# Kernel tuning notes

Hardware: AMD Instinct MI355X
Metric: run time of the kernel (lower is better)

## Reference

```python
"""Hybrid parallel-branch decoder layer (Griffin-style gated merge of two attention mixers).

One layer: x (BATCH, SEQ, D_MODEL) -> pre-RMSNorm -> ONE combined input projection whose
columns are partitioned among
  branch A: multi-head latent attention (DeepSeek-V3 MLA: low-rank q / kv latents, decoupled
            shared rotary key, per-head QK-RMSNorm, dense causal softmax),
  branch B: DSA-style sparse attention (lightning indexer I[t,s] = sum_h w[t,h] relu(q_idx[t,h].k_idx[s]),
            top-k admissible keys per query gathered, MQA with a shared key/value head, per-head
            QK-RMSNorm, T5 learned relative-position bias),
  SiLU gate paths of each branch's width, and per-channel sigmoid merge gates (one per branch).
Each branch output is SiLU-gated, projected to D_MODEL, merged by the sigmoid gates, passed through
the single output projection and added to the residual stream.
Inputs: x (BATCH, SEQ, D_MODEL) f32, positions (BATCH, SEQ) int32 (increasing along SEQ).
Output: (BATCH, SEQ, D_MODEL).
"""
import math
import jax, jax.numpy as jnp
from jax import lax
import numpy as np

D_MODEL = 4096
BATCH = 8
SEQ = 2048
DEPTH = 1

H_A = 16
QK_NOPE = 128
QK_ROPE = 64
QK_DIM_A = QK_NOPE + QK_ROPE
V_DIM_A = 128
Q_LORA = 1024
KV_LORA = 512
ROPE_THETA = 10000.0
H_B = 16
HEAD_DIM_B = 128
IDX_HEADS = 32
IDX_DIM = 64
TOPK_MAX = 256
N_BUCKETS = 32
MAX_DISTANCE = 128
Q_BLOCK = 128
EPS = 1e-6

WIDTH_A = H_A * V_DIM_A
WIDTH_B = H_B * HEAD_DIM_B

COL_SIZES = [
    Q_LORA,
    KV_LORA,
    QK_ROPE,
    H_B * HEAD_DIM_B,
    HEAD_DIM_B,
    HEAD_DIM_B,
    IDX_HEADS * IDX_DIM,
    IDX_DIM,
    IDX_HEADS,
    WIDTH_A,
    WIDTH_B,
    D_MODEL,
    D_MODEL,
]
IN_COLS = int(sum(COL_SIZES))
SPLIT_POINTS = [int(v) for v in np.cumsum(COL_SIZES)[:-1]]


def rmsnorm(x, g):
    xf = x.astype(jnp.float32)
    y = xf * lax.rsqrt(jnp.mean(xf * xf, axis=-1, keepdims=True) + EPS)
    return (y * g.astype(jnp.float32)).astype(x.dtype)


def apply_rope(x, pos):
    half = x.shape[-1] // 2
    inv = ROPE_THETA ** (-jnp.arange(half, dtype=jnp.float32) / half)
    ang = pos.astype(jnp.float32)[:, :, None, None] * inv
    cos, sin = jnp.cos(ang), jnp.sin(ang)
    x1 = x[..., :half].astype(jnp.float32)
    x2 = x[..., half:].astype(jnp.float32)
    return jnp.concatenate([x1 * cos - x2 * sin, x1 * sin + x2 * cos], axis=-1).astype(x.dtype)


def t5_bucket(dist):
    max_exact = N_BUCKETS // 2
    n = jnp.maximum(dist, 0)
    nf = jnp.maximum(n, 1).astype(jnp.float32)
    large = max_exact + (jnp.log(nf / max_exact) / math.log(MAX_DISTANCE / max_exact)
                         * (N_BUCKETS - max_exact)).astype(jnp.int32)
    large = jnp.minimum(large, N_BUCKETS - 1)
    return jnp.where(n < max_exact, n, large)


def to_blocks(a):
    b, l = a.shape[0], a.shape[1]
    a = a.reshape((b, l // Q_BLOCK, Q_BLOCK) + a.shape[2:])
    return jnp.moveaxis(a, 1, 0)


def from_blocks(a):
    a = jnp.moveaxis(a, 0, 1)
    return a.reshape((a.shape[0], a.shape[1] * a.shape[2]) + a.shape[3:])


def causal_dense_attention(q, k, v, pos, scale):
    def one(args):
        qi, pi = args
        s = jnp.einsum('bqhd,bshd->bhqs', qi, k, preferred_element_type=jnp.float32) * scale
        mask = pi[:, None, :, None] >= pos[:, None, None, :]
        s = jnp.where(mask, s, -jnp.inf)
        p = jax.nn.softmax(s, axis=-1).astype(v.dtype)
        return jnp.einsum('bhqs,bshd->bqhd', p, v)
    out = lax.map(one, (to_blocks(q), to_blocks(pos)))
    return from_blocks(out)


def indexed_sparse_attention(q, k, v, q_idx, k_idx, w_idx, pos, t5_bias, scale):
    n_keys = k.shape[1]
    topk = min(TOPK_MAX, n_keys // 4)
    gather = jax.vmap(lambda table, idx: table[idx])

    def one(args):
        qi, qxi, wi, pi = args
        logits = jnp.einsum('bqhd,bsd->bqsh', qxi, k_idx, preferred_element_type=jnp.float32)
        score = jnp.einsum('bqsh,bqh->bqs', jax.nn.relu(logits), wi.astype(jnp.float32))
        admissible = pi[:, :, None] >= pos[:, None, :]
        score = jnp.where(admissible, score, -jnp.inf)
        _, sel = lax.top_k(score, topk)
        kg = gather(k, sel)
        vg = gather(v, sel)
        dist = pi[:, :, None] - gather(pos, sel)
        bias = t5_bias[t5_bucket(dist)].astype(jnp.float32)
        s = jnp.einsum('bqhd,bqkd->bqhk', qi, kg, preferred_element_type=jnp.float32) * scale
        s = s + jnp.swapaxes(bias, -1, -2)
        s = jnp.where((dist >= 0)[:, :, None, :], s, -jnp.inf)
        p = jax.nn.softmax(s, axis=-1).astype(vg.dtype)
        return jnp.einsum('bqhk,bqkd->bqhd', p, vg)

    out = lax.map(one, (to_blocks(q), to_blocks(q_idx), to_blocks(w_idx), to_blocks(pos)))
    return from_blocks(out)


def setup_inputs(seed: int = 0) -> dict:
    key = jax.random.key(seed)
    ks = jax.random.split(key, 20)
    f32 = jnp.float32
    nrm = lambda k, shape, fan: jax.random.normal(k, shape, f32) * (fan ** -0.5)
    gain = lambda k, n: 1.0 + 0.05 * jax.random.normal(k, (n,), f32)
    x = jax.random.normal(ks[0], (BATCH, SEQ, D_MODEL), f32)
    offset = jax.random.randint(ks[1], (BATCH, 1), 0, 1024, dtype=jnp.int32)
    positions = offset + jnp.arange(SEQ, dtype=jnp.int32)[None, :]
    return {
        "x": x,
        "positions": positions,
        "g_pre": gain(ks[2], D_MODEL),
        "w_in": nrm(ks[3], (D_MODEL, IN_COLS), D_MODEL),
        "g_q_lat": gain(ks[4], Q_LORA),
        "g_kv_lat": gain(ks[5], KV_LORA),
        "w_uq": nrm(ks[6], (Q_LORA, H_A * QK_DIM_A), Q_LORA),
        "w_ukv": nrm(ks[7], (KV_LORA, H_A * (QK_NOPE + V_DIM_A)), KV_LORA),
        "g_qn_a": gain(ks[8], QK_DIM_A),
        "g_kn_a": gain(ks[9], QK_DIM_A),
        "g_qn_b": gain(ks[10], HEAD_DIM_B),
        "g_kn_b": gain(ks[11], HEAD_DIM_B),
        "t5_bias": 0.5 * jax.random.normal(ks[12], (N_BUCKETS, H_B), f32),
        "p_a": nrm(ks[13], (WIDTH_A, D_MODEL), WIDTH_A),
        "p_b": nrm(ks[14], (WIDTH_B, D_MODEL), WIDTH_B),
        "w_o": nrm(ks[15], (D_MODEL, D_MODEL), D_MODEL),
    }


def reference(x, positions, g_pre, w_in, g_q_lat, g_kv_lat, w_uq, w_ukv, g_qn_a, g_kn_a,
              g_qn_b, g_kn_b, t5_bias, p_a, p_b, w_o):
    b, l, _ = x.shape
    h = x
    for _layer in range(DEPTH):
        hn = rmsnorm(h, g_pre)
        proj = hn @ w_in
        (cq, ckv, k_rope, q_b, k_b, v_b, q_idx, k_idx, w_idx,
         gate_a, gate_b, merge_a, merge_b) = jnp.split(proj, SPLIT_POINTS, axis=-1)

        q_a = (rmsnorm(cq, g_q_lat) @ w_uq).reshape(b, l, H_A, QK_DIM_A)
        kv = (rmsnorm(ckv, g_kv_lat) @ w_ukv).reshape(b, l, H_A, QK_NOPE + V_DIM_A)
        k_nope, v_a = kv[..., :QK_NOPE], kv[..., QK_NOPE:]
        k_r = jnp.broadcast_to(k_rope[:, :, None, :], (b, l, H_A, QK_ROPE))
        k_a = jnp.concatenate([k_nope, k_r], axis=-1)
        q_a = rmsnorm(q_a, g_qn_a)
        k_a = rmsnorm(k_a, g_kn_a)
        q_a = jnp.concatenate([q_a[..., :QK_NOPE], apply_rope(q_a[..., QK_NOPE:], positions)], -1)
        k_a = jnp.concatenate([k_a[..., :QK_NOPE], apply_rope(k_a[..., QK_NOPE:], positions)], -1)
        o_a = causal_dense_attention(q_a, k_a, v_a, positions, QK_DIM_A ** -0.5)
        o_a = o_a.reshape(b, l, WIDTH_A) * jax.nn.silu(gate_a)

        q_bh = rmsnorm(q_b.reshape(b, l, H_B, HEAD_DIM_B), g_qn_b)
        k_bh = rmsnorm(k_b, g_kn_b)
        q_ix = q_idx.reshape(b, l, IDX_HEADS, IDX_DIM)
        w_ix = w_idx * (IDX_HEADS ** -0.5)
        o_b = indexed_sparse_attention(q_bh, k_bh, v_b, q_ix, k_idx, w_ix, positions,
                                       t5_bias, HEAD_DIM_B ** -0.5)
        o_b = o_b.reshape(b, l, WIDTH_B) * jax.nn.silu(gate_b)

        merged = jax.nn.sigmoid(merge_a) * (o_a @ p_a) + jax.nn.sigmoid(merge_b) * (o_b @ p_b)
        h = h + merged @ w_o
    return h
```

## Files before the change

kernel.hip:

```cpp
#include <hip/hip_runtime.h>
#include <hip/hip_cooperative_groups.h>
#include <cstdio>
#include <cstdint>
namespace cg = cooperative_groups;

#ifndef MK_MULTI
#define MK_MULTI 0
#endif

#ifndef MK_DUP
#define MK_DUP -1
#endif
#define LAS __attribute__((address_space(3)))
#define DI __device__ __forceinline__
typedef unsigned short bf16_t;
typedef short bf16x8 __attribute__((ext_vector_type(8)));
typedef short s16x4 __attribute__((ext_vector_type(4)));
typedef float f32x4 __attribute__((ext_vector_type(4)));
typedef float f32x16 __attribute__((ext_vector_type(16)));
typedef unsigned u32x4 __attribute__((ext_vector_type(4)));
typedef unsigned u32x2 __attribute__((ext_vector_type(2)));
typedef int i32x4 __attribute__((ext_vector_type(4)));
typedef __bf16 bf16v2 __attribute__((ext_vector_type(2)));
typedef float f32v2 __attribute__((ext_vector_type(2)));
// ... 324 lines not shown
            const unsigned tg = og / nx;
            if (og + 1u == (tg + 1u) * nx) xb_add(&bar[XB_TOPGEN], 1u);
            else XB_SPIN(xb_ld(&bar[XB_TOPGEN]) == tg, bar);
            __builtin_amdgcn_fence(__ATOMIC_ACQUIRE, "agent");
            xb_add(&bar[XB_XGEN(b.x)], 1u);
            asm volatile("s_waitcnt vmcnt(0)" ::: "memory");
        } else {
            XB_SPIN(xb_ld(&bar[XB_XGEN(b.x)]) == gen, bar);
            __builtin_amdgcn_fence(__ATOMIC_ACQUIRE, "agent");
            asm volatile("s_waitcnt vmcnt(0)" ::: "memory");
        }
    }
    __syncthreads();
}


struct Args {
    const float* x; const int* pos; const float* g_pre; const float* w_in; const float* g_q_lat; const float* g_kv_lat; const float* w_uq; const float* w_ukv;
    const float* g_qn_a; const float* g_kn_a; const float* g_qn_b; const float* g_kn_b; const float* t5; const float* p_a; const float* p_b; const float* w_o;
    float* out; unsigned char* ws; int ph_lo, ph_hi;
};

DI void p0_transpose_item(const float* W, int N, const float* gk, bf16_t* WT, int ldk, int koff, LAS float* scr, int item, int lane) {
    const int nblk = (N + 63) / 64, kb = item / nblk, nb = item % nblk, k0 = 64 * kb, n0 = 64 * nb;
    const bool nv = (n0 + lane) < N;
    const float* wp = W + (size_t)k0 * N + n0 + (nv ? lane : 0);
    float wv_[64];
#pragma unroll
    for (int i = 0; i < 64; ++i) wv_[i] = wp[(size_t)i * N];
#pragma unroll
    for (int i = 0; i < 64; ++i) { float v = nv ? wv_[i] : 0.f; if (gk) v *= gk[k0 + i]; scr[i * 65 + lane] = v; }
    asm volatile("s_waitcnt lgkmcnt(0)" ::: "memory");
    const int c = lane & 7;
#pragma unroll
    for (int j = 0; j < 8; ++j) { const int n = (lane >> 3) + 8 * j; const LAS float* s = scr + (8 * c) * 65 + n;
        u32x4 o; o.x = pk2(s[0 * 65], s[1 * 65]); o.y = pk2(s[2 * 65], s[3 * 65]); o.z = pk2(s[4 * 65], s[5 * 65]); o.w = pk2(s[6 * 65], s[7 * 65]);
        if (n0 + n < N) *(u32x4*)(WT + (size_t)(n0 + n) * ldk + koff + k0 + 8 * c) = o; }
    asm volatile("s_waitcnt lgkmcnt(0)" ::: "memory");
}
DI void p0_prologue(const Args& a, LAS unsigned char* lds, int G) {
    const int tid = threadIdx.x, lane = tid & 63, wave = tid >> 6;
    LAS float* scr = (LAS float*)(lds + wave * 16640);
    const int gw = blockIdx.x * NWAVES + wave, NGW = G * NWAVES;
    bf16_t* WIN_T = (bf16_t*)(a.ws + WS_WIN_T); bf16_t* WUQ_T = (bf16_t*)(a.ws + WS_WUQ_T); bf16_t* WUKV_T = (bf16_t*)(a.ws + WS_WUKV_T);
    bf16_t* PCAT_T = (bf16_t*)(a.ws + WS_PCAT_T); bf16_t* WO_T = (bf16_t*)(a.ws + WS_WO_T); bf16_t* HN = (bf16_t*)(a.ws + WS_HN);
    constexpr int I_IN = (DM / 64) * ((NCOLS + 63) / 64), I_UQ = (1024 / 64) * (3072 / 64), I_UKV = (512 / 64) * (4096 / 64), I_P = (2048 / 64) * (4096 / 64), I_O = (4096 / 64) * (4096 / 64);
    constexpr int NITEMS = I_IN + I_UQ + I_UKV + 2 * I_P + I_O;
    for (int it = gw; it < NITEMS; it += NGW) {
        int r = it;
        if (r < I_IN) { p0_transpose_item(a.w_in, NCOLS, nullptr, WIN_T, DM, 0, scr, r, lane); continue; } r -= I_IN;
        if (r < I_UQ) { p0_transpose_item(a.w_uq, 3072, a.g_q_lat, WUQ_T, 1024, 0, scr, r, lane); continue; } r -= I_UQ;
        if (r < I_UKV) { p0_transpose_item(a.w_ukv, 4096, a.g_kv_lat, WUKV_T, 512, 0, scr, r, lane); continue; } r -= I_UKV;
        if (r < I_P) { p0_transpose_item(a.p_a, 4096, nullptr, PCAT_T, 4096, 0, scr, r, lane); continue; } r -= I_P;
        if (r < I_P) { p0_transpose_item(a.p_b, 4096, nullptr, PCAT_T, 4096, 2048, scr, r, lane); continue; } r -= I_P;
        p0_transpose_item(a.w_o, 4096, nullptr, WO_T, 4096, 0, scr, r, lane);
    }
    { u32x4* z = (u32x4*)(WIN_T + (size_t)NCOLS * DM); const int n16 = (LDP - NCOLS) * DM * 2 / 16;
      for (int i = blockIdx.x * NTHREADS + tid; i < n16; i += G * NTHREADS) z[i] = (u32x4){0u, 0u, 0u, 0u}; }
    for (int m = gw; m < M; m += NGW) {
        const f32x4* xr = (const f32x4*)(a.x + (size_t)m * DM) + lane; const f32x4* gr = (const f32x4*)a.g_pre + lane;
        f32x4 v[16]; float s = 0.f;
#pragma unroll
        for (int j = 0; j < 16; ++j) { v[j] = xr[64 * j]; s += (v[j].x * v[j].x + v[j].y * v[j].y) + (v[j].z * v[j].z + v[j].w * v[j].w); }
        const float rs = rsqrtf(wave_sum(s) * (1.f / DM) + EPS);
        u32x2* o8 = (u32x2*)(HN + (size_t)m * DM) + lane;
#pragma unroll
        for (int j = 0; j < 16; ++j) { const f32x4 g = gr[64 * j]; u32x2 w; w.x = pk2(v[j].x * rs * g.x, v[j].y * rs * g.y); w.y = pk2(v[j].z * rs * g.z, v[j].w * rs * g.w); o8[64 * j] = w; }
    }
}

DI void p3_prep(const Args& a, LAS unsigned char* lds, int G) {
    const int tid = threadIdx.x, lane = tid & 63, wave = tid >> 6, hl = lane & 31, hh = lane >> 5;
    const bf16_t* PROJ = (const bf16_t*)(a.ws + WS_PROJ); const bf16_t* QRAW = (const bf16_t*)(a.ws + WS_WIN_T); const bf16_t* KVRAW = (const bf16_t*)(a.ws + WS_HN);
    bf16_t* QA = (bf16_t*)((unsigned char*)a.out + DO_QA); bf16_t* KA = (bf16_t*)((unsigned char*)a.out + DO_KA); bf16_t* VAT = (bf16_t*)((unsigned char*)a.out + DO_VAT);
    bf16_t* QB = (bf16_t*)(a.ws + WS_QB); bf16_t* KBn = (bf16_t*)(a.ws + WS_KB); bf16_t* VBT = (bf16_t*)(a.ws + WS_VBT); bf16_t* KIDX = (bf16_t*)(a.ws + WS_KIDX);
    LAS unsigned short* tile0 = (LAS unsigned short*)lds;
    LAS float* rskv = (LAS float*)(lds + 81920);
    const f32x4 gqa = *(const f32x4*)(a.g_qn_a + 4 * hl); const float gqa1 = a.g_qn_a[128 + hl], gqa2 = a.g_qn_a[160 + hl];
    const f32x4 gka = *(const f32x4*)(a.g_kn_a + 4 * hl); const float gka1 = a.g_kn_a[128 + hl], gka2 = a.g_kn_a[160 + hl];
    const f32x4 gqb = *(const f32x4*)(a.g_qn_b + 4 * hl); const f32x4 gkb = *(const f32x4*)(a.g_kn_b + 4 * hl);
    const float inv_freq = exp2f(-(float)hl * 0.41524101186092029f);
    for (int tl0 = blockIdx.x; tl0 < M / 64; tl0 += G) {
        const int m0 = tl0 * 64;
#pragma unroll 1
        for (int i = 0; i < 8; ++i) {
            const int tl = wave * 8 + i, m = m0 + tl, b = m / L, l = m % L;
            const bf16_t* pr = PROJ + (size_t)m * LDP;
            const u32x4 c0 = *(const u32x4*)(pr + C_CQ + lane * 16), c1 = *(const u32x4*)(pr + C_CQ + lane * 16 + 8), c2 = *(const u32x4*)(pr + C_CKV + lane * 8);
            const int posm = a.pos[m];
            const unsigned short kr1u = pr[C_KROPE + hl], kr2u = pr[C_KROPE + 32 + hl];
            const u32x2 wkb = *(const u32x2*)(pr + C_KB + 4 * hl);
            u32x2 wki = (u32x2){0u, 0u}; if (lane < 16) wki = *(const u32x2*)(pr + C_KIDX + 4 * lane);
            u32x2 wqa[8], wka[8], wqb[8]; unsigned short q1u[8], q2u[8];
#pragma unroll
            for (int hp = 0; hp < 8; ++hp) { const int head = 2 * hp + hh;
                const bf16_t* sq = QRAW + (size_t)m * 3072 + head * 192; const bf16_t* sk = KVRAW + (size_t)m * 4096 + head * 256;
                wqa[hp] = *(const u32x2*)(sq + 4 * hl); q1u[hp] = sq[128 + hl]; q2u[hp] = sq[160 + hl];
                wka[hp] = *(const u32x2*)(sk + 4 * hl); wqb[hp] = *(const u32x2*)(pr + C_QB + head * 128 + 4 * hl); }
            __builtin_amdgcn_sched_barrier(0);
            const float rs_q = rsqrtf(wave_sum(sumsq8(c0) + sumsq8(c1)) * (1.f / 1024.f) + EPS);
            const float rs_kv = rsqrtf(wave_sum(sumsq8(c2)) * (1.f / 512.f) + EPS);
            if (lane == 0) rskv[tl] = rs_kv;
            const float ang = (float)posm * inv_freq;
            double tt = (double)ang * 0.15915494309189535; tt -= floor(tt); const float frac = (float)tt;
            const float cs = __builtin_amdgcn_cosf(frac), sn = __builtin_amdgcn_sinf(frac);
            const float kr1 = bf2f(kr1u), kr2 = bf2f(kr2u);
#pragma unroll
            for (int hp = 0; hp < 8; ++hp) {
                const int head = 2 * hp + hh;
                {
                    const u32x2 w = wqa[hp];
                    const float x0 = lo16(w.x) * rs_q, x1 = hi16(w.x) * rs_q, x2 = lo16(w.y) * rs_q, x3 = hi16(w.y) * rs_q;
                    const float r1 = bf2f(q1u[hp]) * rs_q, r2 = bf2f(q2u[hp]) * rs_q;
                    const float ss = half_sum((x0 * x0 + x1 * x1) + (x2 * x2 + x3 * x3) + (r1 * r1 + r2 * r2));
                    const float ri = rsqrtf(ss * (1.f / 192.f) + EPS);
                    const float y1 = r1 * ri * gqa1, y2 = r2 * ri * gqa2;
                    const float o1 = (y1 * cs - y2 * sn) * QSA, o2 = (y1 * sn + y2 * cs) * QSA;
                    bf16_t* dst = QA + ((size_t)(b * 16 + head) * L + l) * 192;
                    u32x2 o; o.x = pk2(x0 * ri * gqa.x * QSA, x1 * ri * gqa.y * QSA); o.y = pk2(x2 * ri * gqa.z * QSA, x3 * ri * gqa.w * QSA);
                    *(u32x2*)(dst + 4 * hl) = o; dst[128 + hl] = (bf16_t)(pk2(o1, 0.f) & 0xffffu); dst[160 + hl] = (bf16_t)(pk2(o2, 0.f) & 0xffffu);
                }
                {
                    const u32x2 w = wka[hp];
                    const float x0 = lo16(w.x) * rs_kv, x1 = hi16(w.x) * rs_kv, x2 = lo16(w.y) * rs_kv, x3 = hi16(w.y) * rs_kv;
                    const float ss = half_sum((x0 * x0 + x1 * x1) + (x2 * x2 + x3 * x3) + (kr1 * kr1 + kr2 * kr2));
                    const float ri = rsqrtf(ss * (1.f / 192.f) + EPS);
                    const float y1 = kr1 * ri * gka1, y2 = kr2 * ri * gka2;
                    const float o1 = y1 * cs - y2 * sn, o2 = y1 * sn + y2 * cs;
                    bf16_t* dst = KA + ((size_t)(b * 16 + head) * L + l) * 192;
                    u32x2 o; o.x = pk2(x0 * ri * gka.x, x1 * ri * gka.y); o.y = pk2(x2 * ri * gka.z, x3 * ri * gka.w);
                    *(u32x2*)(dst + 4 * hl) = o; dst[128 + hl] = (bf16_t)(pk2(o1, 0.f) & 0xffffu); dst[160 + hl] = (bf16_t)(pk2(o2, 0.f) & 0xffffu);
                }
                {
                    const u32x2 w = wqb[hp];
                    const float x0 = lo16(w.x), x1 = hi16(w.x), x2 = lo16(w.y), x3 = hi16(w.y);
                    const float ss = half_sum((x0 * x0 + x1 * x1) + (x2 * x2 + x3 * x3));
                    const float ri = rsqrtf(ss * (1.f / 128.f) + EPS) * QSB;
                    u32x2 o; o.x = pk2(x0 * ri * gqb.x, x1 * ri * gqb.y); o.y = pk2(x2 * ri * gqb.z, x3 * ri * gqb.w);
                    *(u32x2*)(QB + ((size_t)m * 16 + head) * 128 + 4 * hl) = o;
                }
            }
            {
                const u32x2 w = wkb;
                const float x0 = lo16(w.x), x1 = hi16(w.x), x2 = lo16(w.y), x3 = hi16(w.y);
                const float ss = half_sum((x0 * x0 + x1 * x1) + (x2 * x2 + x3 * x3));
                const float ri = rsqrtf(ss * (1.f / 128.f) + EPS);
                u32x2 o; o.x = pk2(x0 * ri * gkb.x, x1 * ri * gkb.y); o.y = pk2(x2 * ri * gkb.z, x3 * ri * gkb.w);
                if (hh == 0) *(u32x2*)(KBn + (size_t)m * 128 + 4 * hl) = o;
            }
            if (lane < 16) *(u32x2*)(KIDX + (size_t)m * 64 + 4 * lane) = wki;
        }
        __syncthreads();
        const int b = m0 / L, l0 = m0 % L;
        for (int mat0 = 0; mat0 < 17; mat0 += 4) {
#pragma unroll
            for (int mm = 0; mm < 4; ++mm) { const int mat = mat0 + mm; if (mat < 17) {
                const int tl = tid >> 3, ch = tid & 7; LAS unsigned short* tile = tile0 + mm * (64 * 136);
                const bf16_t* src = (mat < 16) ? (KVRAW + (size_t)(m0 + tl) * 4096 + mat * 256 + 128 + 16 * ch) : (PROJ + (size_t)(m0 + tl) * LDP + C_VB + 16 * ch);
                const u32x4 v0 = *(const u32x4*)src, v1 = *(const u32x4*)(src + 8);
                *(LAS u32x4*)(tile + tl * 136 + 16 * ch) = v0; *(LAS u32x4*)(tile + tl * 136 + 16 * ch + 8) = v1; } }
            __syncthreads();
#pragma unroll
            for (int mm = 0; mm < 4; ++mm) { const int mat = mat0 + mm; if (mat < 17) {
                const int d = tid >> 2, tg = tid & 3; float f[16]; const LAS unsigned short* tile = tile0 + mm * (64 * 136);
#pragma unroll
                for (int i = 0; i < 16; ++i) { const float sc = (mat < 16) ? rskv[16 * tg + i] : 1.f; f[i] = bf2f(tile[(16 * tg + i) * 136 + d]) * sc; }
                bf16_t* dst = ((mat < 16) ? (VAT + ((size_t)(b * 16 + mat) * 128 + d) * L) : (VBT + ((size_t)b * 128 + d) * L)) + l0 + 16 * tg;
                u32x4 w0, w1; w0.x = pk2(f[0], f[1]); w0.y = pk2(f[2], f[3]); w0.z = pk2(f[4], f[5]); w0.w = pk2(f[6], f[7]);
                w1.x = pk2(f[8], f[9]); w1.y = pk2(f[10], f[11]); w1.z = pk2(f[12], f[13]); w1.w = pk2(f[14], f[15]);
                *(u32x4*)dst = w0; *(u32x4*)(dst + 8) = w1; } }
            __syncthreads();
        }
    }
}

constexpr int VT_PITCH = 136, VT_BYTES = 128 * VT_PITCH;
constexpr int ATT_TB_OFF = 131072, ATT_MASK_OFF = ATT_TB_OFF + 129 * 16 * 4, ATT_KST_OFF = ATT_MASK_OFF + 4096;
static_assert(ATT_KST_OFF + 16384 <= LDS_BYTES, "LDS map");
DI float silu(float g) { return g * __builtin_amdgcn_rcpf(1.f + __expf(-g)); }

#define ATT_WRITE_NEXT() do { if (pre) { LAS unsigned char* kbn = kbase + (buf ^ 1) * KT_BYTES; LAS unsigned char* vbn = vbase + (buf ^ 1) * VT_BYTES; \
            _Pragma("unroll") for (int i = 0; i < KCH; ++i) *(LAS u32x4*)(kbn + klo0 + 2048 * i) = kreg[i]; \
            _Pragma("unroll") for (int i = 0; i < 2; ++i) { *(LAS u32x2*)(vbn + vlo0 + 64 * VT_PITCH * i) = (u32x2){vreg[i].x, vreg[i].y}; *(LAS u32x2*)(vbn + vlo0 + 64 * VT_PITCH * i + 8) = (u32x2){vreg[i].z, vreg[i].w}; } } } while (0)
template <int DQK, bool MB>
DI void attn_core(LAS unsigned char* lds, const bf16_t* Kg, const bf16_t* Vtg, const bf16_t* q0p, const bf16_t* q1p, int nt, int qi0, int qi1, int wave_qmax,
                  const LAS unsigned long long* sm0, const LAS unsigned long long* sm1, const LAS float* tb, const int* posb, int pt0, int pt1,
                  f32x4 (&o)[2][8], float (&lsum)[2]) {
    constexpr int KK = DQK / 32, KT_BYTES = 64 * DQK * 2, KCH = (64 * DQK / 8) / NTHREADS, DCH = DQK / 8;
    int tid_o = threadIdx.x; asm volatile("" : "+v"(tid_o));
    const int tid = tid_o, lane = tid & 63, r = lane & 15, q = lane >> 4;
    constexpr bool ST = false;
    constexpr int NBUF = ST ? 3 : 2, AHEAD = ST ? 2 : 1;
    LAS unsigned char* kbase = lds; LAS unsigned char* vbase = lds + NBUF * KT_BYTES;
    constexpr int KR = 0, KH = KK - KR;
    bf16x8 qf[2][KH];
#pragma unroll
    for (int kk = 0; kk < KH; ++kk) { qf[0][kk] = *(const bf16x8*)(q0p + 32 * kk + 8 * q); qf[1][kk] = *(const bf16x8*)(q1p + 32 * kk + 8 * q); }
#pragma unroll
    for (int ct = 0; ct < 2; ++ct) { lsum[ct] = 0.f;
#pragma unroll
        for (int dt = 0; dt < 8; ++dt) o[ct][dt] = (f32x4){0.f, 0.f, 0.f, 0.f}; }
    float mrow[2] = {-1e30f, -1e30f};
    float tbfar = 0.f; if (MB) tbfar = tb[128 * 16 + r];
    const int skey = tid >> 3, sch = tid & 7;
    const int kgo0 = skey * DQK + sch * 8;
    int klo0; { const int st = (skey >> 4) * KK + (sch >> 2), ob = (skey & 15) * 64 + (sch & 3) * 16; klo0 = st * 1024 + (ob ^ (((ob >> 9) & 1) << 5)); }
    const int vgo0 = skey * L + sch * 8, vlo0 = skey * VT_PITCH + sch * 16;
    u32x4 kreg[KCH], vreg[2];
#pragma unroll
    for (int i = 0; i < KCH; ++i) kreg[i] = *(const u32x4*)(Kg + kgo0 + 64 * i);
#pragma unroll
    for (int i = 0; i < 2; ++i) vreg[i] = *(const u32x4*)(Vtg + vgo0 + 64 * i * L);
#pragma unroll
    for (int i = 0; i < KCH; ++i) *(LAS u32x4*)(kbase + klo0 + 2048 * i) = kreg[i];
#pragma unroll
    for (int i = 0; i < 2; ++i) { *(LAS u32x2*)(vbase + vlo0 + 64 * VT_PITCH * i) = (u32x2){vreg[i].x, vreg[i].y}; *(LAS u32x2*)(vbase + vlo0 + 64 * VT_PITCH * i + 8) = (u32x2){vreg[i].z, vreg[i].w}; }
    if (ST && nt > 1) {
#pragma unroll
        for (int i = 0; i < KCH; ++i) kreg[i] = *(const u32x4*)(Kg + (size_t)64 * DQK + kgo0 + 64 * i);
#pragma unroll
        for (int i = 0; i < 2; ++i) vreg[i] = *(const u32x4*)(Vtg + 64 + vgo0 + 64 * i * L);
#pragma unroll
        for (int i = 0; i < KCH; ++i) *(LAS u32x4*)(kbase + KT_BYTES + klo0 + 2048 * i) = kreg[i];
#pragma unroll
        for (int i = 0; i < 2; ++i) { *(LAS u32x2*)(vbase + VT_BYTES + vlo0 + 64 * VT_PITCH * i) = (u32x2){vreg[i].x, vreg[i].y}; *(LAS u32x2*)(vbase + VT_BYTES + vlo0 + 64 * VT_PITCH * i + 8) = (u32x2){vreg[i].z, vreg[i].w}; }
    }
    __syncthreads();
    const int grp = __builtin_amdgcn_readfirstlane(tid >> 8);
#pragma unroll
    for (int kk = 0; kk < KH; ++kk) asm volatile("" :: "v"(qf[0][kk]), "v"(qf[1][kk]));
    if (ST && grp == 1) { asm volatile("" ::: "memory"); __builtin_amdgcn_s_barrier(); asm volatile("" ::: "memory"); }
    const int ob0 = r * 64 + q * 16, koff = ob0 ^ (((ob0 >> 9) & 1) << 5);
    int kt_far = nt;
    if (MB) { const int tl = (lane < nt) ? lane : (nt - 1); const int pl = posb[64 * tl + 63];
        kt_far = __popcll(__ballot(lane < nt && (pt0 - pl) >= 128)); }
    int buf = 0;
#pragma unroll
    for (int pass = 0; pass < (MB ? 2 : 1); ++pass)
    for (int kt = (pass == 0 ? 0 : kt_far); kt < ((MB && pass == 0) ? kt_far : nt); ++kt) {
        const bool pre = (kt + AHEAD < nt);
        if (pre) {
#pragma unroll
            for (int i = 0; i < KCH; ++i) kreg[i] = *(const u32x4*)(Kg + (size_t)(kt + AHEAD) * 64 * DQK + kgo0 + 64 * i);
#pragma unroll
            for (int i = 0; i < 2; ++i) vreg[i] = *(const u32x4*)(Vtg + (kt + AHEAD) * 64 + vgo0 + 64 * i * L);
        }
        const bool act = MB || 64 * kt <= wave_qmax;
        const LAS unsigned char* kb = kbase + buf * KT_BYTES; const LAS unsigned char* vb = vbase + buf * VT_BYTES;
        f32x4 s[4][2];
        if (act) {
            bf16x8 kfa[KK], kfb[KK];
#pragma unroll
            for (int kk = 0; kk < KK; ++kk) kfa[kk] = *(const LAS bf16x8*)(kb + kk * 1024 + koff);
#pragma unroll
            for (int ks = 0; ks < 4; ++ks) {
                if (ks < 3) {
#pragma unroll
                    for (int kk = 0; kk < KK; ++kk) { const bf16x8 t = *(const LAS bf16x8*)(kb + ((ks + 1) * KK + kk) * 1024 + koff); if (ks & 1) kfa[kk] = t; else kfb[kk] = t; }
                }
                __builtin_amdgcn_sched_barrier(0);
                __builtin_amdgcn_s_setprio(1);
                s[ks][0] = (f32x4){0.f, 0.f, 0.f, 0.f}; s[ks][1] = (f32x4){0.f, 0.f, 0.f, 0.f};
#pragma unroll
                for (int kk = 0; kk < KK; ++kk) { const bf16x8 kf = (ks & 1) ? kfb[kk] : kfa[kk];
                    const bf16x8 qa0 = qf[0][kk], qa1 = qf[1][kk];
                    s[ks][0] = __builtin_amdgcn_mfma_f32_16x16x32_bf16(kf, qa0, s[ks][0], 0, 0, 0);
                    s[ks][1] = __builtin_amdgcn_mfma_f32_16x16x32_bf16(kf, qa1, s[ks][1], 0, 0, 0); }
                __builtin_amdgcn_s_setprio(0);
                __builtin_amdgcn_sched_barrier(0);
            }
        }
        if (ST) { asm volatile("" ::: "memory"); __builtin_amdgcn_s_barrier(); asm volatile("" ::: "memory"); }
        if (act) {
            if (MB) {
                const unsigned long long mw0 = sm0[kt], mw1 = sm1[kt];
                if (pass == 0) {
#pragma unroll
                    for (int ks = 0; ks < 4; ++ks) { const unsigned b0 = (unsigned)(mw0 >> (16 * ks + 4 * q)) & 0xFu, b1 = (unsigned)(mw1 >> (16 * ks + 4 * q)) & 0xFu;
#pragma unroll
                        for (int j = 0; j < 4; ++j) { s[ks][0][j] = ((b0 >> j) & 1u) ? s[ks][0][j] + tbfar : -INFINITY; s[ks][1][j] = ((b1 >> j) & 1u) ? s[ks][1][j] + tbfar : -INFINITY; } }
                } else
                {
                float bv[4][2][4];
#pragma unroll
                for (int ks = 0; ks < 4; ++ks) { const i32x4 pk = *(const i32x4*)(posb + 64 * kt + 16 * ks + 4 * q);
#pragma unroll
                    for (int j = 0; j < 4; ++j) { const int d0 = min(max(pt0 - pk[j], 0), 128), d1 = min(max(pt1 - pk[j], 0), 128);
                        bv[ks][0][j] = tb[d0 * 16 + r]; bv[ks][1][j] = tb[d1 * 16 + r]; } }
                __builtin_amdgcn_sched_barrier(0);
#pragma unroll
                for (int ks = 0; ks < 4; ++ks) { const unsigned b0 = (unsigned)(mw0 >> (16 * ks + 4 * q)) & 0xFu, b1 = (unsigned)(mw1 >> (16 * ks + 4 * q)) & 0xFu;
#pragma unroll
                    for (int j = 0; j < 4; ++j) { s[ks][0][j] = ((b0 >> j) & 1u) ? s[ks][0][j] + bv[ks][0][j] : -INFINITY; s[ks][1][j] = ((b1 >> j) & 1u) ? s[ks][1][j] + bv[ks][1][j] : -INFINITY; } }
                }
            } else if (64 * kt + 63 > wave_qmax - 31) {
#pragma unroll
                for (int ks = 0; ks < 4; ++ks)
#pragma unroll
                    for (int j = 0; j < 4; ++j) { const int key = 64 * kt + 16 * ks + 4 * q + j;
                        s[ks][0][j] = (key <= qi0) ? s[ks][0][j] : -INFINITY; s[ks][1][j] = (key <= qi1) ? s[ks][1][j] : -INFINITY; }
            }
            float alpha2[2];
#pragma unroll
            for (int ct = 0; ct < 2; ++ct) {
                float mx = -INFINITY;
#pragma unroll
                for (int ks = 0; ks < 4; ++ks)
#pragma unroll
                    for (int j = 0; j < 4; ++j) mx = fmaxf(mx, s[ks][ct][j]);
                mx = fmaxf(mx, __shfl_xor(mx, 16)); mx = fmaxf(mx, __shfl_xor(mx, 32));
                const float mnew = fmaxf(mrow[ct], mx), alpha = __builtin_amdgcn_exp2f(mrow[ct] - mnew);
                mrow[ct] = mnew;
                float ps = 0.f;
#pragma unroll
                for (int ks = 0; ks < 4; ++ks)
#pragma unroll
                    for (int j = 0; j < 4; ++j) { const float p = __builtin_amdgcn_exp2f(s[ks][ct][j] - mnew); s[ks][ct][j] = p; ps += p; }
                lsum[ct] = lsum[ct] * alpha + ps; alpha2[ct] = alpha;
            }
            {
#pragma unroll
                for (int ct = 0; ct < 2; ++ct)
#pragma unroll
                    for (int dt = 0; dt < 8; ++dt) o[ct][dt] *= alpha2[ct];
            }
#pragma unroll
            for (int kb2 = 0; kb2 < 2; ++kb2) {
                bf16x8 pb[2];
#pragma unroll
                for (int ct = 0; ct < 2; ++ct) { u32x4 w; w.x = pk2(s[2 * kb2][ct][0], s[2 * kb2][ct][1]); w.y = pk2(s[2 * kb2][ct][2], s[2 * kb2][ct][3]);
                    w.z = pk2(s[2 * kb2 + 1][ct][0], s[2 * kb2 + 1][ct][1]); w.w = pk2(s[2 * kb2 + 1][ct][2], s[2 * kb2 + 1][ct][3]); pb[ct] = __builtin_bit_cast(bf16x8, w); }
                bf16x8 vf[8];
#pragma unroll
                for (int dt = 0; dt < 8; ++dt) { const LAS unsigned char* vp = vb + (16 * dt + r) * VT_PITCH + (32 * kb2 + 4 * q) * 2;
                    const s16x4 lo = *(const LAS s16x4*)vp, hi = *(const LAS s16x4*)(vp + 32);
                    vf[dt] = __builtin_shufflevector(lo, hi, 0, 1, 2, 3, 4, 5, 6, 7); }
                __builtin_amdgcn_sched_barrier(0);
                __builtin_amdgcn_s_setprio(1);
#pragma unroll
                for (int dt = 0; dt < 8; ++dt) {
                    o[0][dt] = __builtin_amdgcn_mfma_f32_16x16x32_bf16(vf[dt], pb[0], o[0][dt], 0, 0, 0);
                    o[1][dt] = __builtin_amdgcn_mfma_f32_16x16x32_bf16(vf[dt], pb[1], o[1][dt], 0, 0, 0); }
                __builtin_amdgcn_s_setprio(0);
                __builtin_amdgcn_sched_barrier(0);
            }
        }
        if (pre) { const int nb = ST ? ((buf == 0) ? 2 : buf - 1) : (buf ^ 1); LAS unsigned char* kbn = kbase + nb * KT_BYTES; LAS unsigned char* vbn = vbase + nb * VT_BYTES;
#pragma unroll
            for (int i = 0; i < KCH; ++i) *(LAS u32x4*)(kbn + klo0 + 2048 * i) = kreg[i];
#pragma unroll
            for (int i = 0; i < 2; ++i) { *(LAS u32x2*)(vbn + vlo0 + 64 * VT_PITCH * i) = (u32x2){vreg[i].x, vreg[i].y}; *(LAS u32x2*)(vbn + vlo0 + 64 * VT_PITCH * i + 8) = (u32x2){vreg[i].z, vreg[i].w}; } }
        __syncthreads();
        buf = ST ? ((buf == 2) ? 0 : buf + 1) : (buf ^ 1);
    }
    if (ST && grp == 0) { asm volatile("" ::: "memory"); __builtin_amdgcn_s_barrier(); asm volatile("" ::: "memory"); }
#pragma unroll
    for (int ct = 0; ct < 2; ++ct) { float l = lsum[ct]; l += __shfl_xor(l, 16); l += __shfl_xor(l, 32); lsum[ct] = l; }
}

DI int crow(int i, int h) { return (i & 3) + 8 * (i >> 2) + 4 * h; }

DI void indexer_unit(LAS unsigned char* lds, LAS unsigned long long* smask_w, const bf16_t* PROJ, const bf16_t* KIDXb, const int* posb, int mb0  , int t_0, int njp, int wave, int lane_in) {
    int lane = lane_in; asm volatile("" : "+v"(lane));
    const int tid = wave * 64 + lane, r = lane & 31, h = lane >> 5;
    LAS unsigned char* kst = lds + ATT_KST_OFF;
    LAS float* sc0 = (LAS float*)(lds + wave * 16384); LAS float* sc1 = sc0 + 2048;
    const int srow = tid >> 3, sch = tid & 7, slo = srow * 128 + ((sch ^ ((srow >> 1) & 7)) * 16);
    { const u32x4 v = *(const u32x4*)(KIDXb + (size_t)srow * 64 + sch * 8); *(LAS u32x4*)(kst + slo) = v; }
    bf16x8 aq[2][4]; float wv[2][16];
#pragma unroll
    for (int ct = 0; ct < 2; ++ct) { const bf16_t* pr = PROJ + (size_t)(mb0 + ct) * LDP;
#pragma unroll
        for (int s2 = 0; s2 < 4; ++s2) aq[ct][s2] = *(const bf16x8*)(pr + C_QIDX + r * 64 + 16 * s2 + 8 * h);
#pragma unroll
        for (int i = 0; i < 16; ++i) wv[ct][i] = bf2f(pr[C_WIDX + crow(i, h)]) * 0.17677669529663687f; }
    const int pos_t0 = posb[t_0], pos_t1 = posb[t_0 + 1];
    u32x4 p1 = (u32x4){0u, 0u, 0u, 0u};
    if (njp > 1) p1 = *(const u32x4*)(KIDXb + (size_t)(64 + srow) * 64 + sch * 8);
    int pk_cur = posb[lane];
    __syncthreads();
    for (int jp = 0; jp < njp; ++jp) {
        const bool pre = (jp + 1 < njp);
        u32x4 p2 = (u32x4){0u, 0u, 0u, 0u}; int pk_nxt = 0;
        if (jp + 2 < njp) p2 = *(const u32x4*)(KIDXb + (size_t)(64 * (jp + 2) + srow) * 64 + sch * 8);
        if (pre) pk_nxt = posb[64 * (jp + 1) + lane];
        const LAS unsigned char* kb = kst + (jp & 1) * 8192;
        float tot[2][2];
#pragma unroll
        for (int hh = 0; hh < 2; ++hh) {
            const int rowl = 32 * hh + r; const LAS unsigned char* rb = kb + rowl * 128; const int sw = (rowl >> 1) & 7;
            bf16x8 bk[4];
#pragma unroll
            for (int s2 = 0; s2 < 4; ++s2) bk[s2] = *(const LAS bf16x8*)(rb + (((2 * s2 + h) ^ sw) * 16));
#pragma unroll
            for (int ct = 0; ct < 2; ++ct) {
                f32x16 acc;
#pragma unroll
                for (int i = 0; i < 16; ++i) acc[i] = 0.f;
#pragma unroll
                for (int s2 = 0; s2 < 4; ++s2) acc = __builtin_amdgcn_mfma_f32_32x32x16_bf16(aq[ct][s2], bk[s2], acc, 0, 0, 0);
                float p = 0.f;
#pragma unroll
                for (int i = 0; i < 16; ++i) p += wv[ct][i] * __builtin_amdgcn_fmed3f(acc[i], 0.f, __builtin_inff());
                p += __shfl_xor(p, 32);
                tot[ct][hh] = p;
            }
        }
        const int key = 64 * jp + lane; const int pk = pk_cur;
        sc0[key] = (pk <= pos_t0) ? (h ? tot[0][1] : tot[0][0]) : -INFINITY;
        sc1[key] = (pk <= pos_t1) ? (h ? tot[1][1] : tot[1][0]) : -INFINITY;
        if (pre) *(LAS u32x4*)(kst + ((jp + 1) & 1) * 8192 + slo) = p1;
        p1 = p2; pk_cur = pk_nxt;
        asm volatile("s_waitcnt lgkmcnt(0)" ::: "memory"); __builtin_amdgcn_s_barrier(); asm volatile("" ::: "memory");
    }
    {
        unsigned ua[32], ub[32]; int na = 0, nb2 = 0;
#pragma unroll
        for (int i = 0; i < 32; ++i) { float fa = -INFINITY, fb = -INFINITY; if (i < njp) { fa = sc0[64 * i + lane]; fb = sc1[64 * i + lane]; }
            const unsigned ba = __float_as_uint(fa), bb = __float_as_uint(fb);
            ua[i] = ba ^ ((ba >> 31) ? 0xFFFFFFFFu : 0x80000000u); ub[i] = bb ^ ((bb >> 31) ? 0xFFFFFFFFu : 0x80000000u);
            na += (ua[i] != 0x007FFFFFu) ? 1 : 0; nb2 += (ub[i] != 0x007FFFFFu) ? 1 : 0; }
        auto wave_total2 = [&](int ca, int cb, int& ta, int& tb) __attribute__((always_inline)) {
            int x = ca | (cb << 16);
            x += __builtin_amdgcn_update_dpp(0, x, 0xB1, 0xF, 0xF, true); x += __builtin_amdgcn_update_dpp(0, x, 0x4E, 0xF, 0xF, true);
            x += __builtin_amdgcn_update_dpp(0, x, 0x141, 0xF, 0xF, true); x += __builtin_amdgcn_update_dpp(0, x, 0x140, 0xF, 0xF, true);
            const int t = __builtin_amdgcn_readlane(x, 0) + __builtin_amdgcn_readlane(x, 16) + __builtin_amdgcn_readlane(x, 32) + __builtin_amdgcn_readlane(x, 48);
            ta = t & 0xFFFF; tb = (t >> 16) & 0xFFFF; };
        int ta, tb; wave_total2(na, nb2, ta, tb);
        unsigned Ta = 0x00800000u, Tb = 0x00800000u;
        bool ra = ta > 256, rb = tb > 256;
        if (ra) Ta = 0u; if (rb) Tb = 0u;
#pragma unroll 1
        for (int bit = 31; bit >= 0 && (ra || rb); --bit) {
            const unsigned ca = Ta | (1u << bit), cb = Tb | (1u << bit); int cnta = 0, cntb = 0;
#pragma unroll
            for (int i = 0; i < 32; ++i) { cnta += (ua[i] >= ca) ? 1 : 0; cntb += (ub[i] >= cb) ? 1 : 0; }
            int wa_, wb_; wave_total2(cnta, cntb, wa_, wb_);
            if (ra) { if (wa_ >= 256) Ta = ca; if (wa_ == 256) ra = false; }
            if (rb) { if (wb_ >= 256) Tb = cb; if (wb_ == 256) rb = false; }
        }
#pragma unroll
        for (int i = 0; i < 32; ++i) { const unsigned long long wa = __ballot(ua[i] >= Ta), wb = __ballot(ub[i] >= Tb); if (lane == 0) { smask_w[i] = wa; smask_w[32 + i] = wb; } }
    }
}

template <bool DOA, bool DOB>
DI void p4_attention(const Args& a, LAS unsigned char* lds, int G) {
    const int tid = threadIdx.x, lane = tid & 63, wave = __builtin_amdgcn_readfirstlane(tid >> 6);
    const bf16_t* PROJ = (const bf16_t*)(a.ws + WS_PROJ);
    const bf16_t* QA = (const bf16_t*)((const unsigned char*)a.out + DO_QA); const bf16_t* KA = (const bf16_t*)((const unsigned char*)a.out + DO_KA); const bf16_t* VAT = (const bf16_t*)((const unsigned char*)a.out + DO_VAT);
    const bf16_t* QB = (const bf16_t*)(a.ws + WS_QB); const bf16_t* KBn = (const bf16_t*)(a.ws + WS_KB); const bf16_t* VBT = (const bf16_t*)(a.ws + WS_VBT); const bf16_t* KIDX = (const bf16_t*)(a.ws + WS_KIDX);
    bf16_t* OCAT = (bf16_t*)(a.ws + WS_HN);
    LAS float* tb = (LAS float*)(lds + ATT_TB_OFF);
    LAS unsigned long long* smask = (LAS unsigned long long*)(lds + ATT_MASK_OFF);
    if (DOB) for (int e = tid; e < 129 * 16; e += NTHREADS) { const int d = e >> 4, hd = e & 15; int bk;
        if (d < 16) bk = d; else { bk = 16 + (int)(logf((float)d / 16.f) / 2.0794415416798357f * 16.f); bk = bk < 31 ? bk : 31; }
        tb[e] = a.t5[bk * 16 + hd] * LOG2E; }
    __syncthreads();
    f32x4 o[2][8]; float lsum[2];
    if (DOA) for (int it = blockIdx.x; it < 256; it += G) {
        const int xq = it & 7, yq = it >> 3, gq = yq >> 2, pq = yq & 3;
        for (int j = 0; j < 4; ++j) {
            const int combo = xq * 16 + 2 * gq + (j >> 1), b = combo >> 4, hd = combo & 15;
            const bf16_t* Kg = KA + (size_t)(b * 16 + hd) * L * 192; const bf16_t* Vtg = VAT + (size_t)(b * 16 + hd) * 128 * L; const bf16_t* Qg = QA + (size_t)(b * 16 + hd) * L * 192;
            const int qb = (j & 1) ? pq : 7 - pq;
            int lo_ = lane; asm volatile("" : "+v"(lo_)); const int r = lo_ & 15, q = lo_ >> 4;
            const int q0 = qb * 256, qi0 = q0 + 32 * wave + r, qi1 = qi0 + 16;
            attn_core<192, false>(lds, Kg, Vtg, Qg + (size_t)qi0 * 192, Qg + (size_t)qi1 * 192, 4 * (qb + 1), qi0, qi1, q0 + 32 * wave + 31, nullptr, nullptr, nullptr, nullptr, 0, 0, o, lsum);
#pragma unroll
            for (int ct = 0; ct < 2; ++ct) { const float inv = __builtin_amdgcn_rcpf(lsum[ct]); const size_t m = (size_t)b * L + (ct ? qi1 : qi0);
                const bf16_t* gp = PROJ + m * LDP + C_GA + hd * 128 + 4 * q; bf16_t* op = OCAT + m * 4096 + hd * 128 + 4 * q;
#pragma unroll
                for (int dt = 0; dt < 8; ++dt) { const u32x2 g = *(const u32x2*)(gp + 16 * dt); const f32x4 v = o[ct][dt] * inv;
                    u32x2 w; w.x = pk2(v[0] * silu(lo16(g.x)), v[1] * silu(hi16(g.x))); w.y = pk2(v[2] * silu(lo16(g.y)), v[3] * silu(hi16(g.y)));
                    *(u32x2*)(op + 16 * dt) = w; } }
        }
    }
    if (DOB) for (int it = blockIdx.x; it < 256; it += G) {
        const int b = it & 7, jx = it >> 3;
        const int* posb = a.pos + (size_t)b * L; const bf16_t* KIDXb = KIDX + (size_t)b * L * 64;
        const bf16_t* Kg = KBn + (size_t)b * L * 128; const bf16_t* Vtg = VBT + (size_t)b * 128 * L;
        for (int j = 0; j < 4; ++j) {
            const int un = (j == 0) ? jx : (j == 1) ? 63 - jx : (j == 2) ? 64 + jx : 127 - jx;
            int lo_ = lane; asm volatile("" : "+v"(lo_)); const int r = lo_ & 15, q = lo_ >> 4;
            const int t0 = un * 16, t_0 = t0 + 2 * wave, t_1 = t_0 + 1;
            indexer_unit(lds, smask + wave * 64, PROJ, KIDXb, posb, b * L + t_0, t_0, ((t0 + 15) >> 6) + 1, wave, lane);
            __syncthreads();
            const bf16_t* qp0 = QB + ((size_t)(b * L + t_0) * 16 + r) * 128; const bf16_t* qp1 = QB + ((size_t)(b * L + t_1) * 16 + r) * 128;
            attn_core<128, true>(lds, Kg, Vtg, qp0, qp1, (t0 + 79) >> 6, 0, 0, 0, smask + (wave * 2 + 0) * 32, smask + (wave * 2 + 1) * 32, tb, posb, posb[t_0], posb[t_1], o, lsum);
#pragma unroll
            for (int ct = 0; ct < 2; ++ct) { const float inv = __builtin_amdgcn_rcpf(lsum[ct]); const size_t m = (size_t)b * L + (ct ? t_1 : t_0);
                const bf16_t* gp = PROJ + m * LDP + C_GB + r * 128 + 4 * q; bf16_t* op = OCAT + m * 4096 + 2048 + r * 128 + 4 * q;
#pragma unroll
                for (int dt = 0; dt < 8; ++dt) { const u32x2 g = *(const u32x2*)(gp + 16 * dt); const f32x4 v = o[ct][dt] * inv;
                    u32x2 w; w.x = pk2(v[0] * silu(lo16(g.x)), v[1] * silu(hi16(g.x))); w.y = pk2(v[2] * silu(lo16(g.y)), v[3] * silu(hi16(g.y)));
                    *(u32x2*)(op + 16 * dt) = w; } }
        }
    }
}

__global__ void __launch_bounds__(NTHREADS, 2) fwd_megakernel(Args a) {
    extern __shared__ __attribute__((aligned(16))) unsigned char lds_raw[];
    LAS unsigned char* lds = (LAS unsigned char*)lds_raw;
    const int G = gridDim.x, lo = a.ph_lo, hi = a.ph_hi;
#define IN(k) (lo <= (k) && (k) < hi)
#if MK_MULTI
#define GSYNC(k) do { } while (0)
#else
    cg::grid_group grid = cg::this_grid();
    volatile LAS unsigned* bst = (volatile LAS unsigned*)(lds + LDS_BYTES - 16);
    if (threadIdx.x < 4) bst[threadIdx.x] = 0u;
    __syncthreads();
    XcdBarrier xbar = xcd_barrier_post((unsigned*)(a.ws + WS_BAR), bst);
    if (a.ph_hi > 1000) grid.sync();
#define GSYNC(k) do { if (IN(k) && IN((k) + 1)) xcd_barrier(xbar); } while (0)
#endif
    bf16_t* PROJ = (bf16_t*)(a.ws + WS_PROJ);
    if (IN(0)) p0_prologue(a, lds, G);
    GSYNC(0);
    if (IN(1)) {
        pg8::Gemm g{(const bf16_t*)(a.ws + WS_HN), (const bf16_t*)(a.ws + WS_WIN_T), M, LDP, DM, DM, DM}; pg8::StaticOrder S; S.init(M, LDP, G, (int)blockIdx.x);
        pg8::EpiBf16 E{PROJ, LDP};
        pg8::gemm_phase<pg8::EpiBf16>(lds, g, S, E);
    }
    GSYNC(1);
    if (IN(2)) {
        { pg8::Gemm g{PROJ + C_CQ, (const bf16_t*)(a.ws + WS_WUQ_T), M, 3072, 1024, LDP, 1024}; pg8::StaticOrder S; S.init(M, 3072, G, (int)blockIdx.x);
          pg8::EpiBf16 E{(bf16_t*)(a.ws + WS_WIN_T), 3072}; pg8::gemm_phase<pg8::EpiBf16>(lds, g, S, E); }
        { pg8::Gemm g{PROJ + C_CKV, (const bf16_t*)(a.ws + WS_WUKV_T), M, 4096, 512, LDP, 512}; pg8::StaticOrder S; S.init(M, 4096, G, (int)blockIdx.x);
          pg8::EpiBf16 E{(bf16_t*)(a.ws + WS_HN), 4096}; pg8::gemm_phase<pg8::EpiBf16>(lds, g, S, E); }
    }
    GSYNC(2);
    if (IN(3)) p3_prep(a, lds, G);
    GSYNC(3);
    if (IN(4)) p4_attention<true, false>(a, lds, G);
    if (IN(5)) p4_attention<false, true>(a, lds, G);
    GSYNC(5);
    if (IN(6)) {
        pg8::Gemm g{(const bf16_t*)(a.ws + WS_HN), (const bf16_t*)(a.ws + WS_PCAT_T), M, 4096, 4096, 4096, 4096}; pg8::StaticOrder S; S.init(M, 4096, G, (int)blockIdx.x);
        pg8::EpiMerge E{(bf16_t*)(a.ws + WS_WIN_T), 4096, PROJ};
        pg8::gemm_phase<pg8::EpiMerge>(lds, g, S, E);
    }
    GSYNC(6);
    if (IN(7)) {
        pg8::Gemm g{(const bf16_t*)(a.ws + WS_WIN_T), (const bf16_t*)(a.ws + WS_WO_T), M, 4096, 4096, 4096, 4096}; pg8::StaticOrder S; S.init(M, 4096, G, (int)blockIdx.x);
        pg8::EpiResid E{a.x, a.out, 4096};
        pg8::gemm_phase<pg8::EpiResid>(lds, g, S, E);
    }
#undef IN
#undef GSYNC
}

extern "C" void kernel_launch(void* const* d_in, const int* in_sizes, int n_in, void* d_out, int out_size, void* d_ws, size_t ws_size, hipStream_t stream) {
    static int grid = 0;
    if (grid == 0) {
        if (n_in != 16 || out_size != M * DM || ws_size < WS_END) { fprintf(stderr, "kernel_launch: unexpected shapes (n_in %d, out %d, ws %zu)\n", n_in, out_size, ws_size); grid = -1; return; }
        int dev = 0, cus = 0, per_cu = 0;
        hipGetDevice(&dev); hipDeviceGetAttribute(&cus, hipDeviceAttributeMultiprocessorCount, dev);
        if (hipFuncSetAttribute((const void*)fwd_megakernel, hipFuncAttributeMaxDynamicSharedMemorySize, LDS_BYTES) != hipSuccess) { fprintf(stderr, "kernel_launch: hipFuncSetAttribute failed\n"); grid = -1; return; }
        if (hipOccupancyMaxActiveBlocksPerMultiprocessor(&per_cu, (const void*)fwd_megakernel, NTHREADS, LDS_BYTES) != hipSuccess || per_cu < 1) per_cu = 1;
        (void)hipGetLastError();
        grid = cus * per_cu;
        if (grid <= 0) grid = 256;
    }
    if (grid < 0) return;
    Args a{};
// ... 15 lines not shown
```

Before: 4.171 ms.

## Prefetch V-transpose tiles into registers, drop setprio, cache mask words in lanes

The V-transpose stage now loads the next group of four source tiles into registers while the current group is transposed, so global latency overlaps with the LDS work. In the MB attention path, the causal mask words are loaded once into lane registers and fetched per tile with readlane instead of an LDS load each iteration. The s_setprio hints around the MFMA blocks are removed. The indexer loop's two-deep register prefetch is reduced to one-deep, and posb is read inside the loop; this shortens the prefetch distance and may expose more latency there.

Result: no change. 4.130 ms (-1.0%).

```diff
diff --git a/kernel.hip b/kernel.hip
--- a/kernel.hip
+++ b/kernel.hip
@@ -500,14 +500,22 @@
         }
         __syncthreads();
         const int b = m0 / L, l0 = m0 % L;
+        u32x4 pv[4][2];
+#pragma unroll
+        for (int mm = 0; mm < 4; ++mm) { const int tl = tid >> 3, ch = tid & 7;
+            const bf16_t* src = KVRAW + (size_t)(m0 + tl) * 4096 + mm * 256 + 128 + 16 * ch;
+            pv[mm][0] = *(const u32x4*)src; pv[mm][1] = *(const u32x4*)(src + 8); }
         for (int mat0 = 0; mat0 < 17; mat0 += 4) {
 #pragma unroll
             for (int mm = 0; mm < 4; ++mm) { const int mat = mat0 + mm; if (mat < 17) {
                 const int tl = tid >> 3, ch = tid & 7; LAS unsigned short* tile = tile0 + mm * (64 * 136);
+                *(LAS u32x4*)(tile + tl * 136 + 16 * ch) = pv[mm][0]; *(LAS u32x4*)(tile + tl * 136 + 16 * ch + 8) = pv[mm][1]; } }
+            __syncthreads();
+#pragma unroll
+            for (int mm = 0; mm < 4; ++mm) { const int mat = mat0 + 4 + mm; if (mat < 17) {
+                const int tl = tid >> 3, ch = tid & 7;
                 const bf16_t* src = (mat < 16) ? (KVRAW + (size_t)(m0 + tl) * 4096 + mat * 256 + 128 + 16 * ch) : (PROJ + (size_t)(m0 + tl) * LDP + C_VB + 16 * ch);
-                const u32x4 v0 = *(const u32x4*)src, v1 = *(const u32x4*)(src + 8);
-                *(LAS u32x4*)(tile + tl * 136 + 16 * ch) = v0; *(LAS u32x4*)(tile + tl * 136 + 16 * ch + 8) = v1; } }
-            __syncthreads();
+                pv[mm][0] = *(const u32x4*)src; pv[mm][1] = *(const u32x4*)(src + 8); } }
 #pragma unroll
             for (int mm = 0; mm < 4; ++mm) { const int mat = mat0 + mm; if (mat < 17) {
                 const int d = tid >> 2, tg = tid & 3; float f[16]; const LAS unsigned short* tile = tile0 + mm * (64 * 136);
@@ -579,6 +587,9 @@
     for (int kk = 0; kk < KH; ++kk) asm volatile("" :: "v"(qf[0][kk]), "v"(qf[1][kk]));
     if (ST && grp == 1) { asm volatile("" ::: "memory"); __builtin_amdgcn_s_barrier(); asm volatile("" ::: "memory"); }
     const int ob0 = r * 64 + q * 16, koff = ob0 ^ (((ob0 >> 9) & 1) << 5);
+    int m0lo = 0, m0hi = 0, m1lo = 0, m1hi = 0;
+    if (MB) { const unsigned long long wa = sm0[lane & 31], wb = sm1[lane & 31];
+        m0lo = (int)(unsigned)wa; m0hi = (int)(unsigned)(wa >> 32); m1lo = (int)(unsigned)wb; m1hi = (int)(unsigned)(wb >> 32); }
     int kt_far = nt;
     if (MB) { const int tl = (lane < nt) ? lane : (nt - 1); const int pl = posb[64 * tl + 63];
         kt_far = __popcll(__ballot(lane < nt && (pt0 - pl) >= 128)); }
@@ -607,21 +618,20 @@
                     for (int kk = 0; kk < KK; ++kk) { const bf16x8 t = *(const LAS bf16x8*)(kb + ((ks + 1) * KK + kk) * 1024 + koff); if (ks & 1) kfa[kk] = t; else kfb[kk] = t; }
                 }
                 __builtin_amdgcn_sched_barrier(0);
-                __builtin_amdgcn_s_setprio(1);
                 s[ks][0] = (f32x4){0.f, 0.f, 0.f, 0.f}; s[ks][1] = (f32x4){0.f, 0.f, 0.f, 0.f};
 #pragma unroll
                 for (int kk = 0; kk < KK; ++kk) { const bf16x8 kf = (ks & 1) ? kfb[kk] : kfa[kk];
                     const bf16x8 qa0 = qf[0][kk], qa1 = qf[1][kk];
                     s[ks][0] = __builtin_amdgcn_mfma_f32_16x16x32_bf16(kf, qa0, s[ks][0], 0, 0, 0);
                     s[ks][1] = __builtin_amdgcn_mfma_f32_16x16x32_bf16(kf, qa1, s[ks][1], 0, 0, 0); }
-                __builtin_amdgcn_s_setprio(0);
                 __builtin_amdgcn_sched_barrier(0);
             }
         }
         if (ST) { asm volatile("" ::: "memory"); __builtin_amdgcn_s_barrier(); asm volatile("" ::: "memory"); }
         if (act) {
             if (MB) {
-                const unsigned long long mw0 = sm0[kt], mw1 = sm1[kt];
+                const unsigned long long mw0 = (unsigned long long)(unsigned)__builtin_amdgcn_readlane(m0lo, kt) | ((unsigned long long)(unsigned)__builtin_amdgcn_readlane(m0hi, kt) << 32);
+                const unsigned long long mw1 = (unsigned long long)(unsigned)__builtin_amdgcn_readlane(m1lo, kt) | ((unsigned long long)(unsigned)__builtin_amdgcn_readlane(m1hi, kt) << 32);
                 if (pass == 0) {
 #pragma unroll
                     for (int ks = 0; ks < 4; ++ks) { const unsigned b0 = (unsigned)(mw0 >> (16 * ks + 4 * q)) & 0xFu, b1 = (unsigned)(mw1 >> (16 * ks + 4 * q)) & 0xFu;
@@ -684,12 +694,10 @@
                     const s16x4 lo = *(const LAS s16x4*)vp, hi = *(const LAS s16x4*)(vp + 32);
                     vf[dt] = __builtin_shufflevector(lo, hi, 0, 1, 2, 3, 4, 5, 6, 7); }
                 __builtin_amdgcn_sched_barrier(0);
-                __builtin_amdgcn_s_setprio(1);
 #pragma unroll
                 for (int dt = 0; dt < 8; ++dt) {
                     o[0][dt] = __builtin_amdgcn_mfma_f32_16x16x32_bf16(vf[dt], pb[0], o[0][dt], 0, 0, 0);
                     o[1][dt] = __builtin_amdgcn_mfma_f32_16x16x32_bf16(vf[dt], pb[1], o[1][dt], 0, 0, 0); }
-                __builtin_amdgcn_s_setprio(0);
                 __builtin_amdgcn_sched_barrier(0);
             }
         }
@@ -723,15 +731,11 @@
 #pragma unroll
         for (int i = 0; i < 16; ++i) wv[ct][i] = bf2f(pr[C_WIDX + crow(i, h)]) * 0.17677669529663687f; }
     const int pos_t0 = posb[t_0], pos_t1 = posb[t_0 + 1];
-    u32x4 p1 = (u32x4){0u, 0u, 0u, 0u};
-    if (njp > 1) p1 = *(const u32x4*)(KIDXb + (size_t)(64 + srow) * 64 + sch * 8);
-    int pk_cur = posb[lane];
     __syncthreads();
     for (int jp = 0; jp < njp; ++jp) {
         const bool pre = (jp + 1 < njp);
-        u32x4 p2 = (u32x4){0u, 0u, 0u, 0u}; int pk_nxt = 0;
-        if (jp + 2 < njp) p2 = *(const u32x4*)(KIDXb + (size_t)(64 * (jp + 2) + srow) * 64 + sch * 8);
-        if (pre) pk_nxt = posb[64 * (jp + 1) + lane];
+        u32x4 preg = (u32x4){0u, 0u, 0u, 0u};
+        if (pre) preg = *(const u32x4*)(KIDXb + (size_t)(64 * (jp + 1) + srow) * 64 + sch * 8);
         const LAS unsigned char* kb = kst + (jp & 1) * 8192;
         float tot[2][2];
 #pragma unroll
@@ -754,12 +758,11 @@
                 tot[ct][hh] = p;
             }
         }
-        const int key = 64 * jp + lane; const int pk = pk_cur;
+        const int key = 64 * jp + lane; const int pk = posb[key];
         sc0[key] = (pk <= pos_t0) ? (h ? tot[0][1] : tot[0][0]) : -INFINITY;
         sc1[key] = (pk <= pos_t1) ? (h ? tot[1][1] : tot[1][0]) : -INFINITY;
-        if (pre) *(LAS u32x4*)(kst + ((jp + 1) & 1) * 8192 + slo) = p1;
-        p1 = p2; pk_cur = pk_nxt;
-        asm volatile("s_waitcnt lgkmcnt(0)" ::: "memory"); __builtin_amdgcn_s_barrier(); asm volatile("" ::: "memory");
+        if (pre) *(LAS u32x4*)(kst + ((jp + 1) & 1) * 8192 + slo) = preg;
+        __syncthreads();
     }
     {
         unsigned ua[32], ub[32]; int na = 0, nb2 = 0;
```
